# Kernel optimization log

Measured on AMD Instinct MI355X. Metric: run time of the kernel, lower is better.

Reference implementation:

```python
"""Hybrid diffusion / flow-matching backbone: 4 interleaved layers over latent tokens with a context prefix.

Layer i uses token mixer (i mod 2): 0 = Conformer convolution module, 1 = differential attention
(2-D axial rotary on latent tokens). Every layer is followed by a dense SwiGLU FFN. All sub-layers are
pre-RMSNorm + adaLN (shift, scale, gate) modulated: latent tokens by c, context tokens by c_ctx,
through the same per-layer linear map. Context tokens share all trunk weights, read only context tokens;
latent queries attend in one softmax to all latent keys plus all context keys.

Inputs:  x (BATCH, SEQ, D_MODEL), c (BATCH, D_MODEL), ctx (BATCH, CTX_LEN, D_MODEL), c_ctx (D_MODEL,),
         plus stacked per-layer parameters.
Output:  latent stream (BATCH, SEQ, D_MODEL) after the final RMSNorm.
"""
import math
import jax, jax.numpy as jnp
from jax import lax

D_MODEL = 1024
BATCH = 8
SEQ = 2048
DEPTH = 4

GRID_W = 64
CTX_LEN = 256
N_MIXERS = 2
N_CONV_LAYERS = (DEPTH + N_MIXERS - 1) // N_MIXERS
N_ATTN_LAYERS = DEPTH // N_MIXERS
CONV_WIDTH = 31
QK_HEAD_DIM = 64
V_HEAD_DIM = 2 * QK_HEAD_DIM
ATTN_HEADS = D_MODEL // V_HEAD_DIM
ROT_AXIS_DIM = QK_HEAD_DIM // 2
ROPE_BASE = 10000.0
Q_BLOCK = 128
FFN_HIDDEN = ((-(-8 * D_MODEL // 3) + 255) // 256) * 256
N_MOD = 6
EPS = 1e-6


def _rmsnorm(x, g):
    xf = x.astype(jnp.float32)
    y = xf * lax.rsqrt(jnp.mean(xf * xf, axis=-1, keepdims=True) + EPS)
    return (y * g.astype(jnp.float32)).astype(x.dtype)


def _layernorm(x, g, b):
    xf = x.astype(jnp.float32)
    mu = jnp.mean(xf, axis=-1, keepdims=True)
    var = jnp.mean(jnp.square(xf - mu), axis=-1, keepdims=True)
    y = (xf - mu) * lax.rsqrt(var + EPS)
    return (y * g.astype(jnp.float32) + b.astype(jnp.float32)).astype(x.dtype)


def _modulate(h, shift, scale):
    return h * (1 + scale) + shift


def _axial_rope_tables(rows, dtype):
    row = jnp.repeat(jnp.arange(rows, dtype=jnp.float32), GRID_W)
    col = jnp.tile(jnp.arange(GRID_W, dtype=jnp.float32), rows)
    inv = ROPE_BASE ** (-2.0 * jnp.arange(ROT_AXIS_DIM // 2, dtype=jnp.float32) / ROT_AXIS_DIM)
    ang_r = row[:, None] * inv[None, :]
    ang_c = col[:, None] * inv[None, :]
    ang = jnp.concatenate([ang_r, ang_r, ang_c, ang_c], axis=-1)
    return jnp.cos(ang).astype(dtype), jnp.sin(ang).astype(dtype)


def _apply_rope(x, cos, sin):
    xs = x.reshape(x.shape[:-1] + (2, 2, ROT_AXIS_DIM // 2))
    rot = jnp.stack([-xs[..., 1, :], xs[..., 0, :]], axis=-2).reshape(x.shape)
    c = cos[None, :, None, None, :]
    s = sin[None, :, None, None, :]
    return x * c + rot * s


def _conv_module(h, pw1_w, pw1_b, dw_w, dw_b, ln_g, ln_b, pw2_w, pw2_b):
    u = h @ pw1_w + pw1_b
    a, g = jnp.split(u, 2, axis=-1)
    u = a * jax.nn.sigmoid(g)
    u = lax.conv_general_dilated(
        u, dw_w[:, None, :].astype(u.dtype), window_strides=(1,),
        padding=[(CONV_WIDTH // 2, CONV_WIDTH // 2)],
        dimension_numbers=('NWC', 'WIO', 'NWC'),
        feature_group_count=D_MODEL) + dw_b
    u = jax.nn.silu(_layernorm(u, ln_g, ln_b))
    return u @ pw2_w + pw2_b


def _qkv(h, w_qkv):
    B, L, _ = h.shape
    q, k, v = jnp.split(h @ w_qkv, 3, axis=-1)
    q = q.reshape(B, L, ATTN_HEADS, 2, QK_HEAD_DIM)
    k = k.reshape(B, L, ATTN_HEADS, 2, QK_HEAD_DIM)
    v = v.reshape(B, L, ATTN_HEADS, V_HEAD_DIM)
    return q, k, v


def _diff_core(q, k, v, lam):
    s = jnp.einsum('bqhrd,bkhrd->bhrqk', q, k, preferred_element_type=jnp.float32)
    p = jax.nn.softmax(s * (1.0 / math.sqrt(QK_HEAD_DIM)), axis=-1)
    a = p[:, :, 0] - lam * p[:, :, 1]
    return jnp.einsum('bhqk,bkhe->bqhe', a.astype(v.dtype), v)


def _diff_attention(n_lat, n_ctx, w_qkv, lam_vec, subln_g, w_o, lam_init, cos, sin, with_ctx):
    B, L, _ = n_lat.shape
    q_l, k_l, v_l = _qkv(n_lat, w_qkv)
    q_c, k_c, v_c = _qkv(n_ctx, w_qkv)
    q_l = _apply_rope(q_l, cos, sin)
    k_l = _apply_rope(k_l, cos, sin)
    lv = lam_vec.astype(jnp.float32)
    lam = jnp.exp(jnp.dot(lv[0], lv[1])) - jnp.exp(jnp.dot(lv[2], lv[3])) + lam_init
    k_all = jnp.concatenate([k_c, k_l], axis=1)
    v_all = jnp.concatenate([v_c, v_l], axis=1)
    nb = L // Q_BLOCK
    qb = jnp.swapaxes(q_l.reshape(B, nb, Q_BLOCK, ATTN_HEADS, 2, QK_HEAD_DIM), 0, 1)
    ob = lax.map(lambda qblk: _diff_core(qblk, k_all, v_all, lam), qb)
    o_l = jnp.swapaxes(ob, 0, 1).reshape(B, L, ATTN_HEADS, V_HEAD_DIM)
    o_l = (_rmsnorm(o_l, subln_g) * (1.0 - lam_init)).reshape(B, L, D_MODEL) @ w_o
    if not with_ctx:
        return o_l, None
    o_c = _diff_core(q_c, k_c, v_c, lam)
    o_c = (_rmsnorm(o_c, subln_g) * (1.0 - lam_init)).reshape(B, n_ctx.shape[1], D_MODEL) @ w_o
    return o_l, o_c


def _swiglu(h, w_in, w_out):
    g, u = jnp.split(h @ w_in, 2, axis=-1)
    return (jax.nn.silu(g) * u) @ w_out


def setup_inputs(seed: int = 0) -> dict:
    key = jax.random.key(seed)
    ks = jax.random.split(key, 22)
    D = D_MODEL

    def nrm(k, shape, scale):
        return jax.random.normal(k, shape, jnp.float32) * scale

    return {
        'x': nrm(ks[0], (BATCH, SEQ, D), 1.0),
        'c': nrm(ks[1], (BATCH, D), 1.0),
        'ctx': nrm(ks[2], (BATCH, CTX_LEN, D), 1.0),
        'c_ctx': nrm(ks[3], (D,), 1.0),
        'mod_w': nrm(ks[4], (DEPTH, D, N_MOD * D), 0.5 * D ** -0.5),
        'mod_b': nrm(ks[5], (DEPTH, N_MOD * D), 0.02),
        'norm_g': 1.0 + nrm(ks[6], (DEPTH, 2, D), 0.02),
        'conv_pw1_w': nrm(ks[7], (N_CONV_LAYERS, D, 2 * D), D ** -0.5),
        'conv_pw1_b': nrm(ks[8], (N_CONV_LAYERS, 2 * D), 0.02),
        'conv_dw_w': nrm(ks[9], (N_CONV_LAYERS, CONV_WIDTH, D), CONV_WIDTH ** -0.5),
        'conv_dw_b': nrm(ks[10], (N_CONV_LAYERS, D), 0.02),
        'conv_ln_g': 1.0 + nrm(ks[11], (N_CONV_LAYERS, D), 0.02),
        'conv_ln_b': nrm(ks[12], (N_CONV_LAYERS, D), 0.02),
        'conv_pw2_w': nrm(ks[13], (N_CONV_LAYERS, D, D), D ** -0.5),
        'conv_pw2_b': nrm(ks[14], (N_CONV_LAYERS, D), 0.02),
        'attn_w_qkv': nrm(ks[15], (N_ATTN_LAYERS, D, 3 * D), D ** -0.5),
        'attn_lambda': nrm(ks[16], (N_ATTN_LAYERS, 4, QK_HEAD_DIM), 0.1),
        'attn_subln_g': 1.0 + nrm(ks[17], (N_ATTN_LAYERS, V_HEAD_DIM), 0.02),
        'attn_w_o': nrm(ks[18], (N_ATTN_LAYERS, D, D), D ** -0.5),
        'ffn_w_in': nrm(ks[19], (DEPTH, D, 2 * FFN_HIDDEN), D ** -0.5),
        'ffn_w_out': nrm(ks[20], (DEPTH, FFN_HIDDEN, D), FFN_HIDDEN ** -0.5),
        'final_g': 1.0 + nrm(ks[21], (D,), 0.02),
    }


def reference(x, c, ctx, c_ctx, mod_w, mod_b, norm_g,
              conv_pw1_w, conv_pw1_b, conv_dw_w, conv_dw_b, conv_ln_g, conv_ln_b, conv_pw2_w, conv_pw2_b,
              attn_w_qkv, attn_lambda, attn_subln_g, attn_w_o,
              ffn_w_in, ffn_w_out, final_g):
    L = x.shape[1]
    ROWS = L // GRID_W
    cos, sin = _axial_rope_tables(ROWS, x.dtype)
    s_lat = jax.nn.silu(c)
    s_ctx = jax.nn.silu(c_ctx)
    h_lat, h_ctx = x, ctx
    for i in range(DEPTH):
        with_ctx = i < DEPTH - 1
        m_l = jnp.split((s_lat @ mod_w[i] + mod_b[i])[:, None, :], N_MOD, axis=-1)
        m_c = jnp.split((s_ctx @ mod_w[i] + mod_b[i])[None, None, :], N_MOD, axis=-1)
        n_l = _modulate(_rmsnorm(h_lat, norm_g[i, 0]), m_l[0], m_l[1])
        n_c = _modulate(_rmsnorm(h_ctx, norm_g[i, 0]), m_c[0], m_c[1])
        j = i // N_MIXERS
        if i % N_MIXERS == 0:
            cp = (conv_pw1_w[j], conv_pw1_b[j], conv_dw_w[j], conv_dw_b[j],
                  conv_ln_g[j], conv_ln_b[j], conv_pw2_w[j], conv_pw2_b[j])
            y_l = _conv_module(n_l, *cp)
            y_c = _conv_module(n_c, *cp) if with_ctx else None
        else:
            lam_init = 0.8 - 0.6 * math.exp(-0.3 * i)
            y_l, y_c = _diff_attention(n_l, n_c, attn_w_qkv[j], attn_lambda[j], attn_subln_g[j],
                                       attn_w_o[j], lam_init, cos, sin, with_ctx)
        h_lat = h_lat + m_l[2] * y_l
        f_l = _modulate(_rmsnorm(h_lat, norm_g[i, 1]), m_l[3], m_l[4])
        h_lat = h_lat + m_l[5] * _swiglu(f_l, ffn_w_in[i], ffn_w_out[i])
        if with_ctx:
            h_ctx = h_ctx + m_c[2] * y_c
            f_c = _modulate(_rmsnorm(h_ctx, norm_g[i, 1]), m_c[3], m_c[4])
            h_ctx = h_ctx + m_c[5] * _swiglu(f_c, ffn_w_in[i], ffn_w_out[i])
    return _rmsnorm(h_lat, final_g)
```

## Files before the change

### kernel.hip

```cpp
#include <hip/hip_runtime.h>
#include <hip/hip_cooperative_groups.h>
#include <cstdio>
namespace cg = cooperative_groups;

#ifndef DUP_FLAG
#define DUP_FLAG 0
#endif
#ifndef MULTI_LAUNCH
#define MULTI_LAUNCH 0
#endif

typedef unsigned short u16;
using bf16x8 = __attribute__((ext_vector_type(8))) short;
using f32x4 = __attribute__((ext_vector_type(4))) float;
using u32x4 = __attribute__((ext_vector_type(4))) unsigned;

constexpr int D = 1024, NB = 8, SEQ = 2048, CTX = 256, DEPTH = 4;
constexpr int TL = NB * SEQ;
constexpr int TCX = NB * CTX;
constexpr int T = TL + TCX;
constexpr int FH = 2816;
constexpr int KEYS = CTX + SEQ;
constexpr int NPH = 2 + 7 * DEPTH;
constexpr float EPS = 1e-6f;

constexpr size_t al256(size_t x) { return (x + 255) & ~(size_t)255; }
constexpr size_t OFF_WPW1 = 0;
constexpr size_t OFF_WPW2 = OFF_WPW1 + al256((size_t)2 * 2048 * 1024 * 2);
constexpr size_t OFF_WQKV = OFF_WPW2 + al256((size_t)2 * 1024 * 1024 * 2);
constexpr size_t OFF_WO = OFF_WQKV + al256((size_t)2 * 3072 * 1024 * 2);
constexpr size_t OFF_WFIN = OFF_WO + al256((size_t)2 * 1024 * 1024 * 2);
constexpr size_t OFF_WFOUT = OFF_WFIN + al256((size_t)4 * 5632 * 1024 * 2);
constexpr size_t OFF_H = OFF_WFOUT + al256((size_t)4 * 1024 * FH * 2);
constexpr size_t OFF_NBUF = OFF_H + al256((size_t)T * 1024 * 4);
constexpr size_t OFF_BIG = OFF_NBUF + al256((size_t)T * 1024 * 2);
constexpr size_t OFF_VBUF = OFF_BIG + al256((size_t)T * 3072 * 2);
constexpr size_t OFF_MODV = OFF_VBUF + al256((size_t)T * 1024 * 2);
constexpr size_t OFF_ROPE = OFF_MODV + al256((size_t)4 * 9 * 6144 * 4);
constexpr size_t WS_NEED = OFF_ROPE + al256((size_t)1024 * 8);

struct Params {
  const float* in[22];
  float* outp;
  char* ws;
  __device__ __forceinline__ const float* x() const { return in[0]; }
  __device__ __forceinline__ const float* c() const { return in[1]; }
  __device__ __forceinline__ const float* ctx() const { return in[2]; }
  __device__ __forceinline__ const float* c_ctx() const { return in[3]; }
  __device__ __forceinline__ const float* mod_w() const { return in[4]; }
  __device__ __forceinline__ const float* mod_b() const { return in[5]; }
  __device__ __forceinline__ const float* norm_g() const { return in[6]; }
  __device__ __forceinline__ const float* pw1_w() const { return in[7]; }
  __device__ __forceinline__ const float* pw1_b() const { return in[8]; }
  __device__ __forceinline__ const float* dw_w() const { return in[9]; }
  __device__ __forceinline__ const float* dw_b() const { return in[10]; }
  __device__ __forceinline__ const float* ln_g() const { return in[11]; }
  __device__ __forceinline__ const float* ln_b() const { return in[12]; }
  __device__ __forceinline__ const float* pw2_w() const { return in[13]; }
  __device__ __forceinline__ const float* pw2_b() const { return in[14]; }
  __device__ __forceinline__ const float* wqkv() const { return in[15]; }
  __device__ __forceinline__ const float* lam() const { return in[16]; }
  __device__ __forceinline__ const float* subln() const { return in[17]; }
  __device__ __forceinline__ const float* wo() const { return in[18]; }
  __device__ __forceinline__ const float* ffn_in() const { return in[19]; }
  __device__ __forceinline__ const float* ffn_out() const { return in[20]; }
  __device__ __forceinline__ const float* final_g() const { return in[21]; }
  __device__ __forceinline__ float* out() const { return outp; }
  __device__ __forceinline__ u16* w_pw1() const { return (u16*)(ws + OFF_WPW1); }
  __device__ __forceinline__ u16* w_pw2() const { return (u16*)(ws + OFF_WPW2); }
  __device__ __forceinline__ u16* w_qkv() const { return (u16*)(ws + OFF_WQKV); }
  __device__ __forceinline__ u16* w_o() const { return (u16*)(ws + OFF_WO); }
  __device__ __forceinline__ u16* w_fin() const { return (u16*)(ws + OFF_WFIN); }
  __device__ __forceinline__ u16* w_fout() const { return (u16*)(ws + OFF_WFOUT); }
  __device__ __forceinline__ float* h() const { return (float*)(ws + OFF_H); }
  __device__ __forceinline__ u16* nbuf() const { return (u16*)(ws + OFF_NBUF); }
  __device__ __forceinline__ u16* big() const { return (u16*)(ws + OFF_BIG); }
  __device__ __forceinline__ u16* vbuf() const { return (u16*)(ws + OFF_VBUF); }
  __device__ __forceinline__ float* modv() const { return (float*)(ws + OFF_MODV); }
  __device__ __forceinline__ float2* rope() const { return (float2*)(ws + OFF_ROPE); }
};

typedef __bf16 bf2v __attribute__((ext_vector_type(2)));
typedef float f2v __attribute__((ext_vector_type(2)));
__device__ __forceinline__ unsigned pack2(float a, float b) {
  f2v v = {a, b};
  bf2v r = __builtin_convertvector(v, bf2v);
  return *(unsigned*)&r;
}
__device__ __forceinline__ u16 f2bf(float f) { return (u16)(pack2(f, 0.f) & 0xffffu); }
__device__ __forceinline__ float bf2f(unsigned v) { return __uint_as_float(v << 16); }
__device__ __forceinline__ int tile_off(int row, int chunk) { return row * 128 + (((chunk ^ row) & 7) << 4); }
__device__ __forceinline__ float fexp2(float x) { return __builtin_amdgcn_exp2f(x); }
__device__ __forceinline__ float sigmoidf_(float x) { return __builtin_amdgcn_rcpf(1.f + __expf(-x)); }

__device__ __forceinline__ int otid() { int t = threadIdx.x; asm volatile("" : "+v"(t)); return t; }

struct WDesc { const float* sp; u16* dp; int N, K; };
__device__ __forceinline__ WDesc wconv_decode(const Params& p, int item, int tid) {
  int K, N, half = 0, tpl, ntN, base;
  const float* src; u16* dst;
  if (item < 1024)      { base = 0;    K = 1024; N = 2048; half = 1024; tpl = 512;  ntN = 32; src = p.pw1_w();  dst = p.w_pw1(); }
  else if (item < 1536) { base = 1024; K = 1024; N = 1024;              tpl = 256;  ntN = 16; src = p.pw2_w();  dst = p.w_pw2(); }
  else if (item < 3072) { base = 1536; K = 1024; N = 3072;              tpl = 768;  ntN = 48; src = p.wqkv();   dst = p.w_qkv(); }
  else if (item < 3584) { base = 3072; K = 1024; N = 1024;              tpl = 256;  ntN = 16; src = p.wo();     dst = p.w_o(); }
  else if (item < 9216) { base = 3584; K = 1024; N = 5632; half = 2816; tpl = 1408; ntN = 88; src = p.ffn_in(); dst = p.w_fin(); }
  else                  { base = 9216; K = 2816; N = 1024;              tpl = 704;  ntN = 16; src = p.ffn_out(); dst = p.w_fout(); }
  const int it = item - base;
  const int l = it / tpl, rem = it % tpl, kt = rem / ntN, nt = rem % ntN;
  src += (size_t)l * K * N; dst += (size_t)l * K * N;
  const int nl = tid & 63, kk0 = tid >> 6;
  const int np = nt * 64 + nl;
  int sc = np;
// ... 53 lines not shown
      for (int r = 0; r < 9; ++r) a[r] = 0.f;
      const float* wp = p.mod_w() + ((size_t)i * 1024 + wid * 256) * 6144 + cgp * 64 + lane;
#pragma unroll 4
      for (int k4 = 0; k4 < 256; k4 += 4) {
        float w0 = wp[(size_t)(k4 + 0) * 6144], w1 = wp[(size_t)(k4 + 1) * 6144];
        float w2 = wp[(size_t)(k4 + 2) * 6144], w3 = wp[(size_t)(k4 + 3) * 6144];
#pragma unroll
        for (int r = 0; r < 9; ++r) {
          float4 sv = *(const float4*)&s[r * 1024 + wid * 256 + k4];
          a[r] += sv.x * w0 + sv.y * w1 + sv.z * w2 + sv.w * w3;
        }
      }
#pragma unroll
      for (int r = 0; r < 9; ++r) red[(wid * 9 + r) * 64 + lane] = a[r];
      __syncthreads();
      for (int idx = tid; idx < 9 * 64; idx += 256) {
        int r = idx >> 6, l = idx & 63;
        float v = red[(0 * 9 + r) * 64 + l] + red[(1 * 9 + r) * 64 + l] + red[(2 * 9 + r) * 64 + l] + red[(3 * 9 + r) * 64 + l];
        v += p.mod_b()[i * 6144 + cgp * 64 + l];
        p.modv()[((size_t)i * 9 + r) * 6144 + cgp * 64 + l] = v;
      }
      __syncthreads();
    }
  }
  if (blockIdx.x == gridDim.x - 1) {
    for (int idx = tid; idx < 1024; idx += 256) {
      int pos = idx >> 4, f = idx & 15;
      float inv = powf(10000.f, -(float)f / 16.f);
      float ang = (float)pos * inv;
      p.rope()[idx] = make_float2(cosf(ang), sinf(ang));
    }
  }
  wconv_loop(p, smem);
  {
    const float4* x4 = (const float4*)p.x(); const float4* c4 = (const float4*)p.ctx(); float4* h4 = (float4*)p.h();
    for (int idx = blockIdx.x * 256 + tid; idx < T * 256; idx += gridDim.x * 256)
      h4[idx] = idx < TL * 256 ? x4[idx] : c4[idx - TL * 256];
  }
}

__device__ void norm_phase(const Params& p, int layer, int which, int M) {
  const int tid = otid(), wid = tid >> 6, lane = tid & 63;
  const float* g = p.norm_g() + (layer * 2 + which) * 1024;
  const int stride = gridDim.x * 4;
  for (int row = blockIdx.x * 4 + wid; row < M; row += 2 * stride) {
    const int rowB = row + stride;
    const bool hasB = rowB < M;
    const int rB = hasB ? rowB : row;
    const float4* hpA = (const float4*)(p.h() + (size_t)row * 1024);
    const float4* hpB = (const float4*)(p.h() + (size_t)rB * 1024);
    float4 va[4], vb[4];
#pragma unroll
    for (int i = 0; i < 4; ++i) { va[i] = hpA[lane + 64 * i]; vb[i] = hpB[lane + 64 * i]; }
    float sa = 0.f, sb = 0.f;
#pragma unroll
    for (int i = 0; i < 4; ++i) {
      sa += va[i].x * va[i].x + va[i].y * va[i].y + va[i].z * va[i].z + va[i].w * va[i].w;
      sb += vb[i].x * vb[i].x + vb[i].y * vb[i].y + vb[i].z * vb[i].z + vb[i].w * vb[i].w;
    }
#pragma unroll
    for (int o = 32; o >= 1; o >>= 1) { sa += __shfl_xor(sa, o); sb += __shfl_xor(sb, o); }
    const float rstdA = rsqrtf(sa * (1.f / 1024.f) + EPS), rstdB = rsqrtf(sb * (1.f / 1024.f) + EPS);
    const int ra = row < TL ? row / SEQ : 8, rb = rB < TL ? rB / SEQ : 8;
    const float* mva = p.modv() + ((size_t)layer * 9 + ra) * 6144;
    const float* mvb = p.modv() + ((size_t)layer * 9 + rb) * 6144;
    const int so = (which ? 3 : 0) * 1024, co = (which ? 4 : 1) * 1024;
    uint2* opA = (uint2*)(p.nbuf() + (size_t)row * 1024);
    uint2* opB = (uint2*)(p.nbuf() + (size_t)rB * 1024);
#pragma unroll
    for (int i = 0; i < 4; ++i) {
      const int c4 = lane + 64 * i;
      const float4 gg = ((const float4*)g)[c4];
      {
        const float4 s4 = ((const float4*)(mva + co))[c4], h4 = ((const float4*)(mva + so))[c4];
        float y0 = va[i].x * rstdA * gg.x * (1.f + s4.x) + h4.x, y1 = va[i].y * rstdA * gg.y * (1.f + s4.y) + h4.y;
        float y2 = va[i].z * rstdA * gg.z * (1.f + s4.z) + h4.z, y3 = va[i].w * rstdA * gg.w * (1.f + s4.w) + h4.w;
        opA[c4] = make_uint2(pack2(y0, y1), pack2(y2, y3));
      }
      if (hasB) {
        const float4 s4 = ((const float4*)(mvb + co))[c4], h4 = ((const float4*)(mvb + so))[c4];
        float y0 = vb[i].x * rstdB * gg.x * (1.f + s4.x) + h4.x, y1 = vb[i].y * rstdB * gg.y * (1.f + s4.y) + h4.y;
        float y2 = vb[i].z * rstdB * gg.z * (1.f + s4.z) + h4.z, y3 = vb[i].w * rstdB * gg.w * (1.f + s4.w) + h4.w;
        opB[c4] = make_uint2(pack2(y0, y1), pack2(y2, y3));
      }
    }
  }
}

__device__ void final_phase(const Params& p) {
  const int tid = otid(), wid = tid >> 6, lane = tid & 63;
  for (int row = blockIdx.x * 4 + wid; row < TL; row += gridDim.x * 4) {
    const float4* hp = (const float4*)(p.h() + (size_t)row * 1024);
    float4 v[4];
    float ss = 0.f;
#pragma unroll
    for (int i = 0; i < 4; ++i) { v[i] = hp[lane + 64 * i]; ss += v[i].x * v[i].x + v[i].y * v[i].y + v[i].z * v[i].z + v[i].w * v[i].w; }
#pragma unroll
    for (int o = 32; o >= 1; o >>= 1) ss += __shfl_xor(ss, o);
    float rstd = rsqrtf(ss * (1.f / 1024.f) + EPS);
    float4* op = (float4*)(p.out() + (size_t)row * 1024);
#pragma unroll
    for (int i = 0; i < 4; ++i) {
      int c4 = lane + 64 * i;
      float4 gg = ((const float4*)p.final_g())[c4];
      float4 ov = make_float4(v[i].x * rstd * gg.x, v[i].y * rstd * gg.y, v[i].z * rstd * gg.z, v[i].w * rstd * gg.w);
      op[c4] = ov;
    }
  }
}

template <int K, int EPI>
__device__ __forceinline__ void gemm_run(const Params& p, const u16* __restrict__ A, const u16* __restrict__ Bt,
                          int Mt, int Nt, int layer, int gidx, const float* __restrict__ bias, char* smem) {
  const int tid = otid(), wid = tid >> 6, lane = tid & 63, wr = wid >> 1, wc = wid & 1, fr = lane & 15, fq = lane >> 4;
  const int xcd = blockIdx.x & 7, rank = blockIdx.x >> 3, rpx = gridDim.x >> 3;
  const int SN = (Nt & 7) == 0 ? 8 : 4, SM = 64 / SN;
  const int nsn = Nt / SN, total_s = (Mt / SM) * nsn;
  const int cq = rank < 64 ? (64 - rank + rpx - 1) / rpx : 0;
  const int nsx = xcd < total_s ? (total_s - xcd + 7) / 8 : 0;
  const int ntile = cq * nsx;
  if (ntile == 0) return;
#define TILE_MN(i_, mt_, nt_)                                              \
  {                                                                        \
    const int si_ = (i_) / cq, qi_ = (i_) - si_ * cq;                      \
    const int sidx_ = xcd + 8 * si_, q_ = rank + rpx * qi_;                \
    const int ms_ = sidx_ / nsn, ns_ = sidx_ - ms_ * nsn;                  \
    mt_ = ms_ * SM + q_ / SN;                                              \
    nt_ = ns_ * SN + q_ % SN;                                              \
  }
  constexpr int nk = K / 64;
  const int lrow = tid >> 3, lc = tid & 7;
  const int toff = lrow * K + lc * 8;
  const int loff = tile_off(lrow, lc);
  const int aoff = tile_off(wr * 64 + fr, fq);
  const int boff = tile_off(wc * 64 + fr, fq);
  u32x4 ra0_0, ra1_0, ra2_0, ra3_0, rb0_0, rb1_0, rb2_0, rb3_0;
#define GLD(dst, ptr) dst = *(const u32x4*)(ptr)
#define G_LOAD(S, ko)                          \
  GLD(ra0_##S, pa + 0 * 32 * K + (ko));        \
  GLD(ra1_##S, pa + 1 * 32 * K + (ko));        \
  GLD(ra2_##S, pa + 2 * 32 * K + (ko));        \
  GLD(ra3_##S, pa + 3 * 32 * K + (ko));        \
  GLD(rb0_##S, pb + 0 * 32 * K + (ko));        \
  GLD(rb1_##S, pb + 1 * 32 * K + (ko));        \
  GLD(rb2_##S, pb + 2 * 32 * K + (ko));        \
  GLD(rb3_##S, pb + 3 * 32 * K + (ko));
// ... 66 lines not shown
  {
    const unsigned dvoff = (unsigned)(lrow * K + ((lc ^ lrow) & 7) * 8) * 2u;
    const u16* Au = A + (size_t)mt * 128 * K;
    const u16* Bu = Bt + (size_t)nt * 128 * K;
    const unsigned sm0 = __builtin_amdgcn_readfirstlane((unsigned)(size_t)smem) + __builtin_amdgcn_readfirstlane(wid) * 1024u;
#pragma unroll 2
    for (int kt = 0; kt < nk; ++kt) {
      const int cur = kt & 1;
      if (kt + 1 < nk) {
        const unsigned sb = sm0 + (unsigned)(cur ^ 1) * 32768u;
        DMA_LOAD(sb, (kt + 1) * 64)
      }
      __builtin_amdgcn_sched_barrier(0);
      MMA_TILE(smem + cur * 32768, smem + cur * 32768 + 16384)
      __builtin_amdgcn_sched_barrier(0);
      asm volatile("s_waitcnt vmcnt(0)" ::: "memory");
      __syncthreads();
    }
  }
  int mt2 = mt, nt2 = nt;
  if (ti + 1 < ntile) {
    TILE_MN(ti + 1, mt2, nt2)
    pa = A + (size_t)mt2 * 128 * K + toff;
    pb = Bt + (size_t)nt2 * 128 * K + toff;
    if constexpr (EPI != 1) { G_LOAD(0, 0) }
  }
  __builtin_amdgcn_sched_barrier(0);
  const int r0 = brow + wr * 64;
  char* stg = smem + wid * 16384;
  if constexpr (EPI == 0 || EPI == 3) {
    const int OW = (EPI == 0) ? 1024 : FH;
    u16* outp = p.big();
    const int jch0 = (bcol + wc * 64) >> 1;
#pragma unroll
    for (int pp = 0; pp < 2; ++pp) {
      float b0 = 0.f, b1 = 0.f;
      if (bias) { b0 = bias[jch0 + pp * 16 + fr]; b1 = bias[1024 + jch0 + pp * 16 + fr]; }
#pragma unroll
      for (int mi = 0; mi < 4; ++mi)
#pragma unroll
        for (int j = 0; j < 4; ++j) {
          float a = acc[mi][2 * pp][j] + b0, g = acc[mi][2 * pp + 1][j] + b1;
          float sg = sigmoidf_(EPI == 0 ? g : a);
          float v = (EPI == 0) ? a * sg : a * sg * g;
          *(u16*)(stg + (mi * 16 + fq * 4 + j) * 80 + (pp * 16 + fr) * 2) = f2bf(v);
        }
    }
    __syncthreads();
#pragma unroll
    for (int it = 0; it < 4; ++it) {
      const int row = it * 16 + (lane >> 2), ch = lane & 3;
      u32x4 val = *(const u32x4*)(stg + row * 80 + ch * 16);
      *(u32x4*)(outp + (size_t)(r0 + row) * OW + jch0 + ch * 8) = val;
    }
    __syncthreads();
  } else if constexpr (EPI == 2) {
    float* sf = (float*)stg;
#pragma unroll
    for (int mi = 0; mi < 4; ++mi)
#pragma unroll
      for (int ni = 0; ni < 4; ++ni)
#pragma unroll
        for (int j = 0; j < 4; ++j) sf[(mi * 16 + fq * 4 + j) * 64 + ((ni ^ fq) << 4) + fr] = acc[mi][ni][j];
    __syncthreads();
    {
      const int r = brow < TL ? brow / SEQ : 8;
      const int c = lane & 15, rsub = lane >> 4;
      const int col0 = bcol + wc * 64 + c * 4;
      const float4 g4 = *(const float4*)(p.modv() + ((size_t)layer * 9 + r) * 6144 + gidx * 1024 + col0);
      float4 b4 = make_float4(0.f, 0.f, 0.f, 0.f);
      if (bias) b4 = *(const float4*)(bias + col0);
      float* hrow = p.h() + (size_t)(r0 + rsub) * 1024 + col0;
      const float* srow = sf + rsub * 64 + (c & 3) * 4;
#pragma unroll 1
      for (int it4 = 0; it4 < 4; ++it4) {
#pragma unroll
        for (int u = 0; u < 4; ++u) {
          const int grp = (c >> 2) ^ u;
          const float4 a4 = *(const float4*)(srow + u * 256 + grp * 16);
          float4* hp = (float4*)(hrow + u * 4096);
          float4 hv = *hp;
          hv.x += g4.x * (a4.x + b4.x); hv.y += g4.y * (a4.y + b4.y); hv.z += g4.z * (a4.z + b4.z); hv.w += g4.w * (a4.w + b4.w);
          *hp = hv;
        }
        hrow += 16 * 1024;
        srow += 16 * 64;
      }
    }
    __syncthreads();
  } else {
    const int region = nt >> 3, hd = nt & 7;
    const bool lat = brow < TL;
    const int b = lat ? brow / SEQ : (brow - TL) / CTX;
    const int kb = lat ? 256 + (r0 - b * SEQ) : (r0 - TL - b * CTX);
    const size_t bh = (size_t)(b * 8 + hd);
    u16* qb = p.big(); u16* kbuf = p.big() + (size_t)T * 1024; u16* vt = p.big() + (size_t)T * 2048;
    if (region < 2) {
      u16* dst = (region == 0 ? qb : kbuf) + ((bh * 2 + wc) * KEYS + kb) * 64;
      const float qs = region == 0 ? 0.125f * 1.44269504088896f : 1.f;
#pragma unroll
      for (int mi = 0; mi < 4; ++mi)
#pragma unroll
        for (int j = 0; j < 4; ++j) {
          int rl = mi * 16 + fq * 4 + j;
          float x0 = acc[mi][0][j], x1 = acc[mi][1][j], x2 = acc[mi][2][j], x3 = acc[mi][3][j];
          if (lat) {
            int t = kb - 256 + rl;
            float2 cr = p.rope()[(t >> 6) * 16 + fr], cc = p.rope()[(t & 63) * 16 + fr];
            float y0 = x0 * cr.x - x1 * cr.y, y1 = x1 * cr.x + x0 * cr.y;
            float y2 = x2 * cc.x - x3 * cc.y, y3 = x3 * cc.x + x2 * cc.y;
            x0 = y0; x1 = y1; x2 = y2; x3 = y3;
          }
          char* sp = stg + rl * 144 + fr * 2;
          *(u16*)(sp) = f2bf(x0 * qs); *(u16*)(sp + 32) = f2bf(x1 * qs); *(u16*)(sp + 64) = f2bf(x2 * qs); *(u16*)(sp + 96) = f2bf(x3 * qs);
          if (j == 3) asm volatile("" ::: "memory");
        }
      __syncthreads();
#pragma unroll
      for (int it = 0; it < 8; ++it) {
        const int row = it * 8 + (lane >> 3), ch = lane & 7;
        u32x4 val = *(const u32x4*)(stg + row * 144 + ch * 16);
        *(u32x4*)(dst + (size_t)row * 64 + ch * 8) = val;
      }
      __syncthreads();
    } else {
#pragma unroll
      for (int ni = 0; ni < 4; ++ni) {
        const int e = ni * 16 + fr;
#pragma unroll
        for (int mi = 0; mi < 4; ++mi) {
          int slot = (mi >> 1) * 32 + fq * 8 + (mi & 1) * 4;
          *(uint2*)(stg + e * 144 + slot * 2) = make_uint2(pack2(acc[mi][ni][0], acc[mi][ni][1]), pack2(acc[mi][ni][2], acc[mi][ni][3]));
        }
      }
      __syncthreads();
      u16* dp = vt + (bh * 128 + wc * 64) * KEYS + kb;
#pragma unroll
      for (int it = 0; it < 8; ++it) {
        const int row = it * 8 + (lane >> 3), ch = lane & 7;
        u32x4 val = *(const u32x4*)(stg + row * 144 + ch * 16);
        *(u32x4*)(dp + (size_t)row * KEYS + ch * 8) = val;
      }
      __syncthreads();
    }
  }
  if constexpr (EPI == 1) { if (ti + 1 < ntile) { G_LOAD(0, 0) } }
  mt = mt2; nt = nt2;
  }
#undef GLD
#undef VMWAIT
#undef G_LOAD
#undef L_STORE
#undef MMA_TILE
#undef MMA_TILE_N
#undef MMA_TILE_DB
#undef DMA1
#undef DMA_LOAD
#undef TILE_MN
}

__device__ void gemm_phase(const Params& p, const u16* A, const u16* Bt, int K, int Mt, int Nt, int epi, int layer, int gidx,
                           const float* bias, char* smem) {
  if (K != 1024) gemm_run<FH, 2>(p, A, Bt, Mt, Nt, layer, gidx, bias, smem);
  else if (epi == 0) gemm_run<1024, 0>(p, A, Bt, Mt, Nt, layer, gidx, bias, smem);
  else if (epi == 1) gemm_run<1024, 1>(p, A, Bt, Mt, Nt, layer, gidx, bias, smem);
  else if (epi == 2) gemm_run<1024, 2>(p, A, Bt, Mt, Nt, layer, gidx, bias, smem);
  else gemm_run<1024, 3>(p, A, Bt, Mt, Nt, layer, gidx, bias, smem);
}

__device__ void conv_phase(const Params& p, int j, int M, char* smem) {
  const int tid = otid(), wid = tid >> 6, lane = tid & 63;
  float* cbuf = (float*)smem;
  const u16* U = p.big();
  for (int item = blockIdx.x; item < M / 8; item += gridDim.x) {
    const int t0 = item * 8;
    int s0, s1;
    if (t0 < TL) { s0 = (t0 / SEQ) * SEQ; s1 = s0 + SEQ; } else { s0 = TL + ((t0 - TL) / CTX) * CTX; s1 = s0 + CTX; }
#pragma unroll 1
    for (int g = 0; g < 2; ++g) {
      const int c = g * 512 + tid * 2;
      float acc[8][2];
      float w[31][2];
#pragma unroll
      for (int k = 0; k < 31; ++k) { float2 wv = *(const float2*)(p.dw_w() + ((size_t)j * 31 + k) * 1024 + c); w[k][0] = wv.x; w[k][1] = wv.y; }
      float2 bv = *(const float2*)(p.dw_b() + j * 1024 + c);
#pragma unroll
      for (int o = 0; o < 8; ++o) { acc[o][0] = bv.x; acc[o][1] = bv.y; }
#pragma unroll
      for (int ti = 0; ti < 38; ++ti) {
        int tin = t0 - 15 + ti;
        bool valid = tin >= s0 && tin < s1;
        int tc = min(max(tin, s0), s1 - 1);
        unsigned raw = *(const unsigned*)(U + (size_t)tc * 1024 + c);
        if (!valid) raw = 0u;
        float x0 = bf2f(raw & 0xffffu), x1 = bf2f(raw >> 16);
#pragma unroll
        for (int o = 0; o < 8; ++o) {
          const int k = ti - o;
          if (k >= 0 && k < 31) { acc[o][0] += x0 * w[k][0]; acc[o][1] += x1 * w[k][1]; }
        }
// ... 193 lines not shown
                                            pack2(O[e][qs][2] * rstd * sg.z, O[e][qs][3] * rstd * sg.w));
      }
    }
  }
  __syncthreads();
}

__device__ void attn_phase(const Params& p, int layer, bool with_ctx, char* smem) {
  const int ja = layer >> 1;
  const float* lv = p.lam() + ja * 256;
  float d01 = 0.f, d23 = 0.f;
  for (int i = 0; i < 64; ++i) { d01 += lv[i] * lv[64 + i]; d23 += lv[128 + i] * lv[192 + i]; }
  const float lam_init = 0.8f - 0.6f * expf(-0.3f * (float)layer);
  const float lam = expf(d01) - expf(d23) + lam_init;
  const float* subg = p.subln() + ja * 128;
  {
    const int xcd = blockIdx.x & 7, rank = blockIdx.x >> 3, rpx = gridDim.x >> 3;
    for (int r = 0; r < 4; ++r)
      for (int q = rank; q < 64; q += rpx) {
        const int bh = r * 16 + xcd * 2 + (q >> 5), qt = q & 31;
        const int b = bh >> 3, hd = bh & 7;
        attn_item(p, b, hd, 256 + qt * 64, KEYS, b * SEQ + qt * 64, lam, 1.f - lam_init, subg, smem);
      }
  }
  if (with_ctx) {
    for (int it = blockIdx.x; it < 256; it += gridDim.x) {
      const int qt = it & 3, hd = (it >> 2) & 7, b = it >> 5;
      attn_item(p, b, hd, qt * 64, CTX, TL + b * CTX + qt * 64, lam, 1.f - lam_init, subg, smem);
    }
  }
}

__device__ void run_phase(const Params& p, int ph_in, char* smem) {
  const int ph = ph_in & 0xffff; const bool noepi = (ph_in >> 16) != 0;
  if (ph == 0) { prologue_phase(p, smem); return; }
  if (ph == NPH - 1) { final_phase(p); return; }
  const int layer = (ph - 1) / 7, sub = (ph - 1) % 7;
  const bool last = layer == DEPTH - 1;
  const int M = last ? TL : T;
  const bool is_conv = (layer & 1) == 0;
  const int j = layer >> 1;
  if (sub == 0 || sub == 4) { norm_phase(p, layer, sub == 4 ? 1 : 0, sub == 0 ? T : M); return; }
  if (sub == 2) {
    if (is_conv) conv_phase(p, j, T, smem);
    else attn_phase(p, layer, !last, smem);
    return;
  }
  const u16 *A, *Bt; int K = 1024, Nt, epi, gidx = 0, mtiles = M / 128; const float* bias = nullptr;
  if (sub == 1) {
    A = p.nbuf(); mtiles = T / 128;
    if (is_conv) { Bt = p.w_pw1() + (size_t)j * 2048 * 1024; Nt = 16; epi = 0; bias = p.pw1_b() + j * 2048; }
    else { Bt = p.w_qkv() + (size_t)j * 3072 * 1024; Nt = 24; epi = 1; }
  } else if (sub == 3) {
    A = p.vbuf(); Nt = 8; epi = 2; gidx = 2;
    if (is_conv) { Bt = p.w_pw2() + (size_t)j * 1024 * 1024; bias = p.pw2_b() + j * 1024; }
    else Bt = p.w_o() + (size_t)j * 1024 * 1024;
  } else if (sub == 5) {
    A = p.nbuf(); Bt = p.w_fin() + (size_t)layer * 5632 * 1024; Nt = 44; epi = 3;
  } else {
    A = p.big(); Bt = p.w_fout() + (size_t)layer * 1024 * FH; K = FH; Nt = 8; epi = 2; gidx = 5;
  }
  gemm_phase(p, A, Bt, K, mtiles, Nt, epi, layer, gidx, bias, smem);
}

__device__ __forceinline__ unsigned xcc_id() { return (unsigned)__builtin_amdgcn_s_getreg((3 << 11) | 20) & 0xFu; }
__device__ __forceinline__ void grid_barrier(unsigned* bar, unsigned xcc, unsigned k, unsigned nloc, unsigned nx) {
  __syncthreads();
  if (threadIdx.x == 0) {
    unsigned a = __hip_atomic_fetch_add(&bar[1024 + xcc * 64], 1u, __ATOMIC_RELAXED, __HIP_MEMORY_SCOPE_AGENT) + 1u;
    if (a == k * nloc) {
      __builtin_amdgcn_fence(__ATOMIC_RELEASE, "agent");
      asm volatile("s_waitcnt vmcnt(0)" ::: "memory");
      __hip_atomic_fetch_add(&bar[2048], 1u, __ATOMIC_RELAXED, __HIP_MEMORY_SCOPE_AGENT);
    }
    while (__hip_atomic_load(&bar[2048], __ATOMIC_RELAXED, __HIP_MEMORY_SCOPE_AGENT) < k * nx) __builtin_amdgcn_s_sleep(2);
    __builtin_amdgcn_fence(__ATOMIC_ACQUIRE, "agent");
    asm volatile("s_waitcnt vmcnt(0)" ::: "memory");
  }
  __syncthreads();
}

__global__ void __launch_bounds__(256, 2) mega(Params p, int ph_begin, int ph_end, int use_sync) {
  __shared__ __attribute__((aligned(16))) char smem[65536];
  __shared__ unsigned s_cnt[2];
  cg::grid_group grid = cg::this_grid();
  unsigned* bar = (unsigned*)(p.ws + WS_NEED);
  const unsigned xcc = xcc_id();
  if (use_sync && threadIdx.x == 0) __hip_atomic_fetch_add(&bar[xcc * 64], 1u, __ATOMIC_RELAXED, __HIP_MEMORY_SCOPE_AGENT);
  unsigned k = 0, nloc = 1, nx = 1;
  for (int ph = ph_begin; ph < ph_end; ++ph) {
    run_phase(p, ph, smem);
#ifdef DUP_MASK
    if (ph > ph_begin) {
      const int sub = (ph >= 1 && ph < NPH - 1) ? (ph - 1) % 7 : -1, layer = (ph - 1) / 7;
      bool dup = false;
// ... 54 lines not shown
```

Measured before the change: 3.671 ms.

## Fuse RMSNorm and adaLN modulation into residual GEMM epilogues and consumer GEMMs

Removes the standalone norm phases after layer 0. The residual-add epilogue of each output projection now also writes the un-normalized, gain-and-scale-weighted bf16 activations and atomically accumulates row sums of squares. The consuming GEMM then applies the per-row rsqrt and adds a precomputed shift-times-weight vector (cvec, computed once in a new phase) in its epilogue. This cuts grid barriers and full passes over the residual stream, at the cost of float atomics, extra epilogue work and a shift-bias matvec precomputation.

```diff
diff --git a/kernel.hip b/kernel.hip
--- a/kernel.hip
+++ b/kernel.hip
@@ -21,7 +21,7 @@
 constexpr int T = TL + TCX;
 constexpr int FH = 2816;
 constexpr int KEYS = CTX + SEQ;
-constexpr int NPH = 2 + 7 * DEPTH;
+constexpr int NPH = 2 + 6 + 5 * (DEPTH - 1);
 constexpr float EPS = 1e-6f;
 
 constexpr size_t al256(size_t x) { return (x + 255) & ~(size_t)255; }
@@ -37,7 +37,9 @@
 constexpr size_t OFF_VBUF = OFF_BIG + al256((size_t)T * 3072 * 2);
 constexpr size_t OFF_MODV = OFF_VBUF + al256((size_t)T * 1024 * 2);
 constexpr size_t OFF_ROPE = OFF_MODV + al256((size_t)4 * 9 * 6144 * 4);
-constexpr size_t WS_NEED = OFF_ROPE + al256((size_t)1024 * 8);
+constexpr size_t OFF_ROWSS = OFF_ROPE + al256((size_t)1024 * 8);
+constexpr size_t OFF_CVEC = OFF_ROWSS + al256((size_t)8 * T * 4);
+constexpr size_t WS_NEED = OFF_CVEC + al256((size_t)8 * 9 * 5632 * 4);
 
 struct Params {
   const float* in[22];
@@ -78,6 +80,8 @@
   __device__ __forceinline__ u16* vbuf() const { return (u16*)(ws + OFF_VBUF); }
   __device__ __forceinline__ float* modv() const { return (float*)(ws + OFF_MODV); }
   __device__ __forceinline__ float2* rope() const { return (float2*)(ws + OFF_ROPE); }
+  __device__ __forceinline__ float* rowss() const { return (float*)(ws + OFF_ROWSS); }
+  __device__ __forceinline__ float* cvec() const { return (float*)(ws + OFF_CVEC); }
 };
 
 typedef __bf16 bf2v __attribute__((ext_vector_type(2)));
@@ -197,6 +201,7 @@
     }
   }
   wconv_loop(p, smem);
+  for (int idx = blockIdx.x * 256 + tid; idx < 8 * T; idx += gridDim.x * 256) p.rowss()[idx] = 0.f;
   {
     const float4* x4 = (const float4*)p.x(); const float4* c4 = (const float4*)p.ctx(); float4* h4 = (float4*)p.h();
     for (int idx = blockIdx.x * 256 + tid; idx < T * 256; idx += gridDim.x * 256)
@@ -206,8 +211,11 @@
 
 __device__ void norm_phase(const Params& p, int layer, int which, int M) {
   const int tid = otid(), wid = tid >> 6, lane = tid & 63;
-  const float* g = p.norm_g() + (layer * 2 + which) * 1024;
+  const int inst = layer * 2 + which;
+  const float* g = p.norm_g() + inst * 1024;
   const int stride = gridDim.x * 4;
+  const int co = (which ? 4 : 1) * 1024;
+  float* rs = p.rowss() + (size_t)inst * T;
   for (int row = blockIdx.x * 4 + wid; row < M; row += 2 * stride) {
     const int rowB = row + stride;
     const bool hasB = rowB < M;
@@ -225,11 +233,10 @@
     }
 #pragma unroll
     for (int o = 32; o >= 1; o >>= 1) { sa += __shfl_xor(sa, o); sb += __shfl_xor(sb, o); }
-    const float rstdA = rsqrtf(sa * (1.f / 1024.f) + EPS), rstdB = rsqrtf(sb * (1.f / 1024.f) + EPS);
+    if (lane == 0) { rs[row] = sa; if (hasB) rs[rB] = sb; }
     const int ra = row < TL ? row / SEQ : 8, rb = rB < TL ? rB / SEQ : 8;
-    const float* mva = p.modv() + ((size_t)layer * 9 + ra) * 6144;
-    const float* mvb = p.modv() + ((size_t)layer * 9 + rb) * 6144;
-    const int so = (which ? 3 : 0) * 1024, co = (which ? 4 : 1) * 1024;
+    const float* mva = p.modv() + ((size_t)layer * 9 + ra) * 6144 + co;
+    const float* mvb = p.modv() + ((size_t)layer * 9 + rb) * 6144 + co;
     uint2* opA = (uint2*)(p.nbuf() + (size_t)row * 1024);
     uint2* opB = (uint2*)(p.nbuf() + (size_t)rB * 1024);
 #pragma unroll
@@ -237,18 +244,79 @@
       const int c4 = lane + 64 * i;
       const float4 gg = ((const float4*)g)[c4];
       {
-        const float4 s4 = ((const float4*)(mva + co))[c4], h4 = ((const float4*)(mva + so))[c4];
-        float y0 = va[i].x * rstdA * gg.x * (1.f + s4.x) + h4.x, y1 = va[i].y * rstdA * gg.y * (1.f + s4.y) + h4.y;
-        float y2 = va[i].z * rstdA * gg.z * (1.f + s4.z) + h4.z, y3 = va[i].w * rstdA * gg.w * (1.f + s4.w) + h4.w;
-        opA[c4] = make_uint2(pack2(y0, y1), pack2(y2, y3));
+        const float4 s4 = ((const float4*)mva)[c4];
+        opA[c4] = make_uint2(pack2(va[i].x * gg.x * (1.f + s4.x), va[i].y * gg.y * (1.f + s4.y)),
+                             pack2(va[i].z * gg.z * (1.f + s4.z), va[i].w * gg.w * (1.f + s4.w)));
       }
       if (hasB) {
-        const float4 s4 = ((const float4*)(mvb + co))[c4], h4 = ((const float4*)(mvb + so))[c4];
-        float y0 = vb[i].x * rstdB * gg.x * (1.f + s4.x) + h4.x, y1 = vb[i].y * rstdB * gg.y * (1.f + s4.y) + h4.y;
-        float y2 = vb[i].z * rstdB * gg.z * (1.f + s4.z) + h4.z, y3 = vb[i].w * rstdB * gg.w * (1.f + s4.w) + h4.w;
-        opB[c4] = make_uint2(pack2(y0, y1), pack2(y2, y3));
-      }
-    }
+        const float4 s4 = ((const float4*)mvb)[c4];
+        opB[c4] = make_uint2(pack2(vb[i].x * gg.x * (1.f + s4.x), vb[i].y * gg.y * (1.f + s4.y)),
+                             pack2(vb[i].z * gg.z * (1.f + s4.z), vb[i].w * gg.w * (1.f + s4.w)));
+      }
+    }
+  }
+}
+
+__device__ void cvec_phase(const Params& p, char* smem) {
+  const int tid = otid(), wid = tid >> 6, lane = tid & 63;
+  float* sh = (float*)smem;
+  for (int vb = blockIdx.x; vb < 512; vb += gridDim.x) {
+    int inst = 0, rem = vb;
+#pragma unroll 1
+    for (; inst < 8; ++inst) {
+      const int nb = (inst & 1) ? 88 : (((inst >> 1) & 1) ? 48 : 32);
+      if (rem < nb) break;
+      rem -= nb;
+    }
+    const int l = inst >> 1, which = inst & 1;
+    const u16* Bt;
+    if (which) Bt = p.w_fin() + (size_t)l * 5632 * 1024;
+    else if ((l & 1) == 0) Bt = p.w_pw1() + (size_t)(l >> 1) * 2048 * 1024;
+    else Bt = p.w_qkv() + (size_t)(l >> 1) * 3072 * 1024;
+    const int so = (which ? 3 : 0) * 1024;
+    for (int idx = tid; idx < 9 * 1024; idx += 256) sh[idx] = p.modv()[((size_t)l * 9 + (idx >> 10)) * 6144 + so + (idx & 1023)];
+    __syncthreads();
+    float* cv = p.cvec() + (size_t)inst * 9 * 5632;
+    const int n0 = rem * 64 + wid * 16;
+#pragma unroll 1
+    for (int g4i = 0; g4i < 4; ++g4i) {
+      u32x4 w0[4], w1[4];
+#pragma unroll
+      for (int q = 0; q < 4; ++q) {
+        const u16* rp = Bt + (size_t)(n0 + g4i * 4 + q) * 1024 + lane * 16;
+        w0[q] = *(const u32x4*)rp; w1[q] = *(const u32x4*)(rp + 8);
+      }
+#pragma unroll
+      for (int q = 0; q < 4; ++q) {
+        float wf[16];
+#pragma unroll
+        for (int e = 0; e < 4; ++e) {
+          wf[2 * e] = bf2f(w0[q][e] & 0xffffu); wf[2 * e + 1] = bf2f(w0[q][e] >> 16);
+          wf[8 + 2 * e] = bf2f(w1[q][e] & 0xffffu); wf[8 + 2 * e + 1] = bf2f(w1[q][e] >> 16);
+        }
+        float acc9[9];
+#pragma unroll
+        for (int r = 0; r < 9; ++r) {
+          const float4* sp = (const float4*)(sh + r * 1024 + lane * 16);
+          float a = 0.f;
+#pragma unroll
+          for (int k4 = 0; k4 < 4; ++k4) {
+            const float4 sv = sp[k4];
+            a += sv.x * wf[4 * k4] + sv.y * wf[4 * k4 + 1] + sv.z * wf[4 * k4 + 2] + sv.w * wf[4 * k4 + 3];
+          }
+          acc9[r] = a;
+        }
+#pragma unroll
+        for (int o = 32; o >= 1; o >>= 1)
+#pragma unroll
+          for (int r = 0; r < 9; ++r) acc9[r] += __shfl_xor(acc9[r], o);
+        if (lane == 0) {
+#pragma unroll
+          for (int r = 0; r < 9; ++r) cv[(size_t)r * 5632 + n0 + g4i * 4 + q] = acc9[r];
+        }
+      }
+    }
+    __syncthreads();
   }
 }
 
@@ -276,7 +344,7 @@
 
 template <int K, int EPI>
 __device__ __forceinline__ void gemm_run(const Params& p, const u16* __restrict__ A, const u16* __restrict__ Bt,
-                          int Mt, int Nt, int layer, int gidx, const float* __restrict__ bias, char* smem) {
+                          int Mt, int Nt, int layer, int gidx, int ninst, const float* __restrict__ bias, char* smem) {
   const int tid = otid(), wid = tid >> 6, lane = tid & 63, wr = wid >> 1, wc = wid & 1, fr = lane & 15, fq = lane >> 4;
   const int xcd = blockIdx.x & 7, rank = blockIdx.x >> 3, rpx = gridDim.x >> 3;
   const int SN = (Nt & 7) == 0 ? 8 : 4, SM = 64 / SN;
@@ -409,15 +477,22 @@
     const int OW = (EPI == 0) ? 1024 : FH;
     u16* outp = p.big();
     const int jch0 = (bcol + wc * 64) >> 1;
+    const float* rsp = p.rowss() + (size_t)ninst * T + r0 + fq * 4;
+    const float* cvp = p.cvec() + ((size_t)ninst * 9 + (brow < TL ? brow / SEQ : 8)) * 5632 + bcol + wc * 64 + fr;
+    float rstd[4][4];
+#pragma unroll
+    for (int mi = 0; mi < 4; ++mi)
+#pragma unroll
+      for (int j = 0; j < 4; ++j) rstd[mi][j] = rsqrtf(rsp[mi * 16 + j] * (1.f / 1024.f) + EPS);
 #pragma unroll
     for (int pp = 0; pp < 2; ++pp) {
-      float b0 = 0.f, b1 = 0.f;
-      if (bias) { b0 = bias[jch0 + pp * 16 + fr]; b1 = bias[1024 + jch0 + pp * 16 + fr]; }
+      float b0 = cvp[pp * 32], b1 = cvp[pp * 32 + 16];
+      if (bias) { b0 += bias[jch0 + pp * 16 + fr]; b1 += bias[1024 + jch0 + pp * 16 + fr]; }
 #pragma unroll
       for (int mi = 0; mi < 4; ++mi)
 #pragma unroll
         for (int j = 0; j < 4; ++j) {
-          float a = acc[mi][2 * pp][j] + b0, g = acc[mi][2 * pp + 1][j] + b1;
+          float a = rstd[mi][j] * acc[mi][2 * pp][j] + b0, g = rstd[mi][j] * acc[mi][2 * pp + 1][j] + b1;
           float sg = sigmoidf_(EPI == 0 ? g : a);
           float v = (EPI == 0) ? a * sg : a * sg * g;
           *(u16*)(stg + (mi * 16 + fq * 4 + j) * 80 + (pp * 16 + fr) * 2) = f2bf(v);
@@ -449,19 +524,31 @@
       if (bias) b4 = *(const float4*)(bias + col0);
       float* hrow = p.h() + (size_t)(r0 + rsub) * 1024 + col0;
       const float* srow = sf + rsub * 64 + (c & 3) * 4;
-#pragma unroll 1
-      for (int it4 = 0; it4 < 4; ++it4) {
-#pragma unroll
-        for (int u = 0; u < 4; ++u) {
-          const int grp = (c >> 2) ^ u;
-          const float4 a4 = *(const float4*)(srow + u * 256 + grp * 16);
-          float4* hp = (float4*)(hrow + u * 4096);
-          float4 hv = *hp;
-          hv.x += g4.x * (a4.x + b4.x); hv.y += g4.y * (a4.y + b4.y); hv.z += g4.z * (a4.z + b4.z); hv.w += g4.w * (a4.w + b4.w);
-          *hp = hv;
+      u16* urow = p.nbuf() + (size_t)(r0 + rsub) * 1024 + col0;
+      float* rsrow = p.rowss() + (size_t)(ninst < 0 ? 0 : ninst) * T + r0 + rsub;
+      float4 gm4 = make_float4(0.f, 0.f, 0.f, 0.f);
+      if (ninst >= 0) {
+        const float4 ng4 = *(const float4*)(p.norm_g() + ninst * 1024 + col0);
+        const float4 sc4 = *(const float4*)(p.modv() + ((size_t)(ninst >> 1) * 9 + r) * 6144 + ((ninst & 1) ? 4 : 1) * 1024 + col0);
+        gm4 = make_float4(ng4.x * (1.f + sc4.x), ng4.y * (1.f + sc4.y), ng4.z * (1.f + sc4.z), ng4.w * (1.f + sc4.w));
+      }
+      float4 hv[16];
+#pragma unroll
+      for (int it = 0; it < 16; ++it) hv[it] = *(const float4*)(hrow + (size_t)it * 4096);
+#pragma unroll
+      for (int it = 0; it < 16; ++it) {
+        const int u = it & 3;
+        const int grp = (c >> 2) ^ u;
+        const float4 a4 = *(const float4*)(srow + it * 256 + grp * 16);
+        float4 v = hv[it];
+        v.x += g4.x * (a4.x + b4.x); v.y += g4.y * (a4.y + b4.y); v.z += g4.z * (a4.z + b4.z); v.w += g4.w * (a4.w + b4.w);
+        *(float4*)(hrow + (size_t)it * 4096) = v;
+        if (ninst >= 0) {
+          *(uint2*)(urow + (size_t)it * 4096) = make_uint2(pack2(v.x * gm4.x, v.y * gm4.y), pack2(v.z * gm4.z, v.w * gm4.w));
+          float sq = v.x * v.x + v.y * v.y + v.z * v.z + v.w * v.w;
+          sq += __shfl_xor(sq, 1); sq += __shfl_xor(sq, 2); sq += __shfl_xor(sq, 4); sq += __shfl_xor(sq, 8);
+          if (c == 0) unsafeAtomicAdd(rsrow + it * 4, sq);
         }
-        hrow += 16 * 1024;
-        srow += 16 * 64;
       }
     }
     __syncthreads();
@@ -472,6 +559,19 @@
     const int kb = lat ? 256 + (r0 - b * SEQ) : (r0 - TL - b * CTX);
     const size_t bh = (size_t)(b * 8 + hd);
     u16* qb = p.big(); u16* kbuf = p.big() + (size_t)T * 1024; u16* vt = p.big() + (size_t)T * 2048;
+    {
+      const float* rsp = p.rowss() + (size_t)ninst * T + r0 + fq * 4;
+      const float* cvp = p.cvec() + ((size_t)ninst * 9 + (lat ? b : 8)) * 5632 + bcol + wc * 64 + fr;
+      const float c0 = cvp[0], c1 = cvp[16], c2 = cvp[32], c3 = cvp[48];
+#pragma unroll
+      for (int mi = 0; mi < 4; ++mi)
+#pragma unroll
+        for (int j = 0; j < 4; ++j) {
+          const float rsd = rsqrtf(rsp[mi * 16 + j] * (1.f / 1024.f) + EPS);
+          acc[mi][0][j] = rsd * acc[mi][0][j] + c0; acc[mi][1][j] = rsd * acc[mi][1][j] + c1;
+          acc[mi][2][j] = rsd * acc[mi][2][j] + c2; acc[mi][3][j] = rsd * acc[mi][3][j] + c3;
+        }
+    }
     if (region < 2) {
       u16* dst = (region == 0 ? qb : kbuf) + ((bh * 2 + wc) * KEYS + kb) * 64;
       const float qs = region == 0 ? 0.125f * 1.44269504088896f : 1.f;
@@ -537,12 +637,12 @@
 }
 
 __device__ void gemm_phase(const Params& p, const u16* A, const u16* Bt, int K, int Mt, int Nt, int epi, int layer, int gidx,
-                           const float* bias, char* smem) {
-  if (K != 1024) gemm_run<FH, 2>(p, A, Bt, Mt, Nt, layer, gidx, bias, smem);
-  else if (epi == 0) gemm_run<1024, 0>(p, A, Bt, Mt, Nt, layer, gidx, bias, smem);
-  else if (epi == 1) gemm_run<1024, 1>(p, A, Bt, Mt, Nt, layer, gidx, bias, smem);
-  else if (epi == 2) gemm_run<1024, 2>(p, A, Bt, Mt, Nt, layer, gidx, bias, smem);
-  else gemm_run<1024, 3>(p, A, Bt, Mt, Nt, layer, gidx, bias, smem);
+                           int ninst, const float* bias, char* smem) {
+  if (K != 1024) gemm_run<FH, 2>(p, A, Bt, Mt, Nt, layer, gidx, ninst, bias, smem);
+  else if (epi == 0) gemm_run<1024, 0>(p, A, Bt, Mt, Nt, layer, gidx, ninst, bias, smem);
+  else if (epi == 1) gemm_run<1024, 1>(p, A, Bt, Mt, Nt, layer, gidx, ninst, bias, smem);
+  else if (epi == 2) gemm_run<1024, 2>(p, A, Bt, Mt, Nt, layer, gidx, ninst, bias, smem);
+  else gemm_run<1024, 3>(p, A, Bt, Mt, Nt, layer, gidx, ninst, bias, smem);
 }
 
 __device__ void conv_phase(const Params& p, int j, int M, char* smem) {
@@ -802,35 +902,38 @@
 }
 
 __device__ void run_phase(const Params& p, int ph_in, char* smem) {
-  const int ph = ph_in & 0xffff; const bool noepi = (ph_in >> 16) != 0;
+  const int ph = ph_in & 0xffff;
   if (ph == 0) { prologue_phase(p, smem); return; }
   if (ph == NPH - 1) { final_phase(p); return; }
-  const int layer = (ph - 1) / 7, sub = (ph - 1) % 7;
+  int layer, sub;
+  if (ph <= 6) { layer = 0; const int t = ph - 1; sub = t < 4 ? t : t + 1; }
+  else { const int t = ph - 7; layer = 1 + t / 5; const int jj = t % 5; sub = jj < 3 ? jj + 1 : jj + 2; }
   const bool last = layer == DEPTH - 1;
   const int M = last ? TL : T;
   const bool is_conv = (layer & 1) == 0;
   const int j = layer >> 1;
-  if (sub == 0 || sub == 4) { norm_phase(p, layer, sub == 4 ? 1 : 0, sub == 0 ? T : M); return; }
+  if (sub == 0) { norm_phase(p, 0, 0, T); cvec_phase(p, smem); return; }
   if (sub == 2) {
     if (is_conv) conv_phase(p, j, T, smem);
     else attn_phase(p, layer, !last, smem);
     return;
   }
-  const u16 *A, *Bt; int K = 1024, Nt, epi, gidx = 0, mtiles = M / 128; const float* bias = nullptr;
+  const u16 *A, *Bt; int K = 1024, Nt, epi, gidx = 0, ninst = -1, mtiles = M / 128; const float* bias = nullptr;
   if (sub == 1) {
-    A = p.nbuf(); mtiles = T / 128;
+    A = p.nbuf(); mtiles = T / 128; ninst = layer * 2;
     if (is_conv) { Bt = p.w_pw1() + (size_t)j * 2048 * 1024; Nt = 16; epi = 0; bias = p.pw1_b() + j * 2048; }
     else { Bt = p.w_qkv() + (size_t)j * 3072 * 1024; Nt = 24; epi = 1; }
   } else if (sub == 3) {
-    A = p.vbuf(); Nt = 8; epi = 2; gidx = 2;
+    A = p.vbuf(); Nt = 8; epi = 2; gidx = 2; ninst = layer * 2 + 1;
     if (is_conv) { Bt = p.w_pw2() + (size_t)j * 1024 * 1024; bias = p.pw2_b() + j * 1024; }
     else Bt = p.w_o() + (size_t)j * 1024 * 1024;
   } else if (sub == 5) {
-    A = p.nbuf(); Bt = p.w_fin() + (size_t)layer * 5632 * 1024; Nt = 44; epi = 3;
+    A = p.nbuf(); Bt = p.w_fin() + (size_t)layer * 5632 * 1024; Nt = 44; epi = 3; ninst = layer * 2 + 1;
   } else {
     A = p.big(); Bt = p.w_fout() + (size_t)layer * 1024 * FH; K = FH; Nt = 8; epi = 2; gidx = 5;
-  }
-  gemm_phase(p, A, Bt, K, mtiles, Nt, epi, layer, gidx, bias, smem);
+    ninst = last ? -1 : (layer + 1) * 2;
+  }
+  gemm_phase(p, A, Bt, K, mtiles, Nt, epi, layer, gidx, ninst, bias, smem);
 }
 
 __device__ __forceinline__ unsigned xcc_id() { return (unsigned)__builtin_amdgcn_s_getreg((3 << 11) | 20) & 0xFu; }
```

Result: no change. 3.608 ms (-1.7%).
